# Kernel optimization log

Measured on AMD Instinct MI355X. Metric: run time of the kernel, lower is better.

The kernel has to match this reference:

```python
import jax
import jax.numpy as jnp
from jax import lax
import numpy as np

D_MODEL = 1024
BATCH = 32
SEQ = 2048
DEPTH = 2
DEC_BATCH = 16
DEC_SEQ = 2048

N_META = 16
W_A = 512
A_BLOCKS = 8
A_BLOCK = W_A // A_BLOCKS
CONV_W = 4
LRU_C = 8.0
W_B = 512
RWKV_HEADS = 8
RWKV_HD = W_B // RWKV_HEADS
LORA_W = 64
LORA_A = 64
LORA_G = 128
B_COLS = 3 * W_B + 2 * LORA_W + 2 * LORA_A + LORA_G
RWKV_GN_EPS = 64e-5
W_C = 512
HGRN_HEADS = 4
HGRN_HD = W_C // HGRN_HEADS
HGRN_CHUNK = 16
RET_HEADS = 4
RET_DK = 64
RET_DV = 128
RET_QK = RET_HEADS * RET_DK
W_D = RET_HEADS * RET_DV
RET_CHUNK = 128
ROPE_BASE = 10000.0
N_BRANCH = 4
W_BRANCH = 512
IN_SIZES = (W_A, W_A, B_COLS, W_C, 2 * W_C, W_C, W_C, RET_QK, RET_QK, W_D, W_D, N_BRANCH * D_MODEL)
N_IN = 2 * W_A + B_COLS + 5 * W_C + 2 * RET_QK + 2 * W_D + N_BRANCH * D_MODEL
N_EXPERTS = 16
D_FF_EXPERT = 2 * D_MODEL
EC_CAPACITY = 2
ALPHA = (2 * DEPTH) ** 0.25
BETA = (8 * DEPTH) ** -0.25
LN_EPS = 1e-5
NORM_EPS = 1e-6


def split_last(u, sizes):
    offs = [int(o) for o in np.cumsum(sizes)[:-1]]
    return jnp.split(u, offs, axis=-1)


def flip_t(t):
    return jnp.flip(t, axis=1)


def layer_norm(x, g, b):
    xf = x.astype(jnp.float32)
    mu = jnp.mean(xf, -1, keepdims=True)
    var = jnp.mean(jnp.square(xf - mu), -1, keepdims=True)
    y = (xf - mu) * lax.rsqrt(var + LN_EPS) * g.astype(jnp.float32) + b.astype(jnp.float32)
    return y.astype(x.dtype)


def head_group_norm(y, eps):
    yf = y.astype(jnp.float32)
    mu = jnp.mean(yf, -1, keepdims=True)
    var = jnp.mean(jnp.square(yf - mu), -1, keepdims=True)
    return (yf - mu) * lax.rsqrt(var + eps)


def head_rms_norm(y, eps):
    yf = y.astype(jnp.float32)
    return yf * lax.rsqrt(jnp.mean(jnp.square(yf), -1, keepdims=True) + eps)


def to_chunks(t, c):
    bn, l, h, x = t.shape
    return t.reshape(bn, l // c, c, h, x).transpose(1, 0, 3, 2, 4).astype(jnp.float32)


def from_chunks(o):
    nc, bn, h, c, x = o.shape
    return o.transpose(1, 0, 3, 2, 4).reshape(bn, nc * c, h, x)


def linear_recurrence(a, b):
    def combine(e1, e2):
        a1, b1 = e1
        a2, b2 = e2
        return a1 * a2, a2 * b1 + b2
    _, h = lax.associative_scan(combine, (a, b), axis=1)
    return h


def rglru_branch(xa, gate, conv_w, conv_b, wr, br, wi, bi, lam):
    bn, l, _ = xa.shape
    xp = jnp.pad(xa, ((0, 0), (CONV_W // 2, CONV_W - 1 - CONV_W // 2), (0, 0)))
    xc = conv_b + sum(xp[:, j:j + l] * conv_w[j] for j in range(CONV_W))
    xb = xc.reshape(bn, l, A_BLOCKS, A_BLOCK)
    h = jnp.zeros((bn, l, W_A), jnp.float32)
    for d in range(2):
        r = jax.nn.sigmoid(jnp.einsum('blgi,gij->blgj', xb, wr[d]).reshape(bn, l, W_A) + br[d])
        i = jax.nn.sigmoid(jnp.einsum('blgi,gij->blgj', xb, wi[d]).reshape(bn, l, W_A) + bi[d])
        log_a = -LRU_C * jax.nn.softplus(-lam[d].astype(jnp.float32)) * r.astype(jnp.float32)
        a = jnp.exp(log_a)
        b = jnp.sqrt(-jnp.expm1(2.0 * log_a)) * (i * xc).astype(jnp.float32)
        if d == 0:
            h = h + linear_recurrence(a, b)
        else:
            h = h + flip_t(linear_recurrence(flip_t(a), flip_t(b)))
    return (jax.nn.gelu(gate.astype(jnp.float32)) * h).astype(xa.dtype)


def rwkv7_scan(r, w, k, v, kk, a):
    bn, l, h, n = r.shape

    def step(s, inp):
        r_t, w_t, k_t, v_t, kk_t, a_t = inp
        sa = jnp.einsum('bhij,bhj->bhi', s, kk_t)
        s = (s * w_t[:, :, None, :] - sa[..., None] * (kk_t * a_t)[:, :, None, :]
             + v_t[..., None] * k_t[:, :, None, :])
        return s, jnp.einsum('bhij,bhj->bhi', s, r_t)

    xs = tuple(jnp.swapaxes(t, 0, 1) for t in (r, w, k, v, kk, a))
    s0 = jnp.zeros((bn, h, n, n), jnp.float32)
    _, y = lax.scan(step, s0, xs)
    return jnp.swapaxes(y, 0, 1)


def rwkv7_branch(cols, mu, w0, w2, a0, a2, g2, k_k, k_a, r_k, lnx_g, lnx_b):
    bn, l, _ = cols.shape
    f32 = jnp.float32
    xp = jnp.pad(cols, ((0, 0), (1, 1), (0, 0)))
    cols = cols + mu * (0.5 * (xp[:, :-2] + xp[:, 2:]) - cols)
    r, k, v, wdn, adn, gdn = split_last(cols, (W_B, W_B, W_B, 2 * LORA_W, 2 * LORA_A, LORA_G))

    def hs(t):
        return t.reshape(bn, l, RWKV_HEADS, RWKV_HD).astype(f32)

    kk = hs(k * k_k)
    kk = kk / jnp.maximum(jnp.sqrt(jnp.sum(jnp.square(kk), -1, keepdims=True)), 1e-12)
    wdn = wdn.reshape(bn, l, 2, LORA_W)
    adn = adn.reshape(bn, l, 2, LORA_A)
    rh, vh = hs(r), hs(v)
    rk = r_k.reshape(RWKV_HEADS, RWKV_HD).astype(f32)
    y = jnp.zeros((bn, l, RWKV_HEADS, RWKV_HD), f32)
    bonus = jnp.zeros_like(y)
    for d in range(2):
        w_log = -jax.nn.softplus(-(w0[d] + jnp.tanh(wdn[:, :, d]) @ w2[d]).astype(f32)) - 0.5
        decay = hs(jnp.exp(-jnp.exp(w_log)))
        a = jax.nn.sigmoid(a0[d] + adn[:, :, d] @ a2[d])
        kd = k * (1.0 + (a - 1.0) * k_a)
        ah, kh = hs(a), hs(kd)
        if d == 0:
            y = y + rwkv7_scan(rh, decay, kh, vh, kk, ah)
        else:
            y = y + flip_t(rwkv7_scan(flip_t(rh), flip_t(decay), flip_t(kh), flip_t(vh),
                                      flip_t(kk), flip_t(ah)))
        bonus = bonus + jnp.sum(rh * kh * rk, -1, keepdims=True) * vh
    g = jnp.einsum('blr,rw->blw', jax.nn.sigmoid(gdn), g2).astype(f32)
    yn = head_group_norm(y, RWKV_GN_EPS).reshape(bn, l, W_B) * lnx_g + lnx_b
    return ((yn + bonus.reshape(bn, l, W_B)) * g).astype(cols.dtype)


def gla_chunk_scan(q, k, v, logf):
    bn, l, h, dk = q.shape
    dv = v.shape[-1]
    c = HGRN_CHUNK
    mask = jnp.tril(jnp.ones((c, c), bool))[:, :, None]

    def step(s, inp):
        q_c, k_c, v_c, lf_c = inp
        bcum = jnp.cumsum(lf_c, axis=-2)
        diff = bcum[:, :, :, None, :] - bcum[:, :, None, :, :]
        dec = jnp.exp(jnp.where(mask, diff, -jnp.inf))
        att = jnp.einsum('bhid,bhijd,bhjd->bhij', q_c, dec, k_c)
        o = (jnp.einsum('bhij,bhje->bhie', att, v_c)
             + jnp.einsum('bhid,bhde->bhie', q_c * jnp.exp(bcum), s))
        b_last = bcum[:, :, -1:, :]
        s = (jnp.exp(b_last[:, :, 0, :])[..., None] * s
             + jnp.einsum('bhjd,bhje->bhde', k_c * jnp.exp(b_last - bcum), v_c))
        return s, o

    s0 = jnp.zeros((bn, h, dk, dv), jnp.float32)
    _, o = lax.scan(step, s0, (to_chunks(q, c), to_chunks(k, c), to_chunks(v, c), to_chunks(logf, c)))
    return from_chunks(o)


def hgrn2_branch(q, f2, i, g, lb, norm_g):
    bn, l, _ = q.shape
    f32 = jnp.float32

    def hs(t):
        return t.reshape(bn, l, HGRN_HEADS, HGRN_HD)

    qh = hs(jax.nn.silu(q.astype(f32)) * HGRN_HD ** -0.5)
    ih = hs(i.astype(f32))
    f2 = f2.astype(f32).reshape(bn, l, 2, W_C)
    log_lb, log_1m_lb = jnp.log(lb), jnp.log1p(-lb)
    o = jnp.zeros((bn, l, HGRN_HEADS, HGRN_HD), f32)
    for d in range(2):
        fr = f2[:, :, d]
        logf = hs(jnp.logaddexp(log_lb, log_1m_lb + jax.nn.log_sigmoid(fr)))
        kh = hs((1.0 - lb) * jax.nn.sigmoid(-fr))
        if d == 0:
            o = o + gla_chunk_scan(qh, kh, ih, logf)
        else:
            o = o + flip_t(gla_chunk_scan(flip_t(qh), flip_t(kh), flip_t(ih), flip_t(logf)))
    on = head_rms_norm(o, NORM_EPS).reshape(bn, l, W_C) * norm_g
    return (on * jax.nn.silu(g.astype(f32))).astype(q.dtype)


def rotary(x, pos):
    half = x.shape[-1] // 2
    inv = ROPE_BASE ** (-jnp.arange(half, dtype=jnp.float32) / half)
    ang = pos.astype(jnp.float32)[:, None] * inv
    cos, sin = jnp.cos(ang)[:, None, :], jnp.sin(ang)[:, None, :]
    xf = x.astype(jnp.float32)
    x1, x2 = xf[..., :half], xf[..., half:]
    return jnp.concatenate([x1 * cos - x2 * sin, x1 * sin + x2 * cos], -1).astype(x.dtype)


def retention_chunk_scan(q, k, v, log_gamma):
    c = RET_CHUNK
    bn, lp, h, dk = q.shape
    dv = v.shape[-1]
    idx = jnp.arange(c, dtype=jnp.float32)
    rel = idx[:, None] - idx[None, :]
    dmat = jnp.where(rel >= 0, jnp.exp(jnp.maximum(rel, 0.0) * log_gamma[:, None, None]), 0.0)
    xi = jnp.exp((idx + 1.0) * log_gamma[:, None])[..., None]
    zeta = jnp.exp((c - 1.0 - idx) * log_gamma[:, None])[..., None]
    g_c = jnp.exp(c * log_gamma)[:, None, None]

    def step(state, inp):
        q_c, k_c, v_c = inp
        att = jnp.einsum('bhid,bhjd->bhij', q_c, k_c) * dmat
        o = (jnp.einsum('bhij,bhje->bhie', att, v_c)
             + jnp.einsum('bhid,bhde->bhie', q_c, state) * xi)
        state = g_c * state + jnp.einsum('bhjd,bhje->bhde', k_c * zeta, v_c)
        return state, o

    s0 = jnp.zeros((bn, h, dk, dv), jnp.float32)
    _, o = lax.scan(step, s0, (to_chunks(q, c), to_chunks(k, c), to_chunks(v, c)))
    return from_chunks(o)
# ... rest of the reference not shown
```

## Files before the change

kernel.hip:

```cpp
#include <hip/hip_runtime.h>
#include <cstdio>
#include <cstdint>
#include <cstddef>

#define LAS __attribute__((address_space(3)))
typedef unsigned short bf16_t;
typedef short bf16x8 __attribute__((ext_vector_type(8)));
typedef float f32x4 __attribute__((ext_vector_type(4)));
typedef float f32x2 __attribute__((ext_vector_type(2)));
typedef unsigned u32x4 __attribute__((ext_vector_type(4)));
typedef unsigned u32x2 __attribute__((ext_vector_type(2)));

constexpr int D = 1024, LSEQ = 2064, NSEQ = 48, NTOK = NSEQ * LSEQ, NMETA = 16, SEQ = 2048, NSEQ0 = 32, TOK0 = NSEQ0 * LSEQ;
constexpr int N_IN = 11136, NLAYER = 2;
constexpr int N1 = 2560, N2 = 3072, NG = 1536, NM = 4096;
constexpr int NE = 16, DFF = 2048, CAP0 = 8256, CAP1 = 4128, EVALID = CAP0 + CAP1, EROWS = 12544, ETILES = EROWS / 256;
constexpr int NTILE_M = NTOK / 256;
static_assert(NTOK % 256 == 0, "token tiling");
constexpr float ALPHA = 1.41421356237f;
constexpr int NTHREADS = 512, NWAVES = 8;
constexpr int LDS_BYTES = 147456;
constexpr int LDS_MISC = LDS_BYTES - 64;

constexpr int U1_AX = 0, U1_R = 512, U1_K = 1024, U1_V = 1536, U1_WDN = 2048, U1_ADN = 2176, U1_GDN = 2304;
constexpr int U2_CQ = 0, U2_CF = 512, U2_CI = 1536, U2_DQ = 2048, U2_DK = 2304, U2_DV = 2560;

constexpr size_t al256(size_t x) { return (x + 255) & ~(size_t)255; }
constexpr size_t WS_CTL = 0, CTL_BYTES = 65536;
constexpr size_t WS_AFF = WS_CTL + CTL_BYTES;
constexpr size_t WS_INV = WS_AFF + al256((size_t)NTOK * 16 * 4);
constexpr size_t WS_STOK = WS_INV + al256((size_t)NTOK * 16 * 4);
constexpr size_t WS_SGATE = WS_STOK + al256((size_t)NE * EROWS * 4);
constexpr size_t WS_HIST = WS_SGATE + al256((size_t)NE * EROWS * 4);
constexpr size_t WS_BON = WS_HIST + al256((size_t)3 * 32 * 1024 * 4);
constexpr size_t WS_G2T = WS_BON + al256((size_t)NTOK * 16 * 4);
constexpr size_t WS_LB = WS_G2T + al256((size_t)2 * 512 * 128 * 2);
constexpr size_t WS_RW2T = WS_LB + al256((size_t)2 * 512 * 4);
constexpr size_t WS_LRUT = WS_RW2T + al256((size_t)2 * 2 * 2 * 512 * 64 * 2);
constexpr size_t WS_HBUF = WS_LRUT + al256((size_t)2 * 2 * 2 * 8 * 64 * 64 * 2);
constexpr size_t WS_W1T = WS_HBUF + al256((size_t)NTOK * D * 2);
constexpr size_t WS_W2T = WS_W1T + al256((size_t)2 * N1 * D * 2);
constexpr size_t WS_WGT = WS_W2T + al256((size_t)2 * N2 * D * 2);
constexpr size_t WS_WMT = WS_WGT + al256((size_t)2 * NG * D * 2);
constexpr size_t WS_WBT = WS_WMT + al256((size_t)2 * NM * D * 2);
constexpr size_t WS_WOT = WS_WBT + al256((size_t)2 * 4 * D * 512 * 2);
constexpr size_t WS_R = WS_WOT + al256((size_t)2 * D * D * 2);
constexpr size_t SZ_TD2 = (size_t)NTOK * D * 2;
constexpr size_t R_BR = WS_R;
constexpr size_t R_U = WS_R + 2 * SZ_TD2;
constexpr size_t R_PB = R_U;
constexpr size_t R_MERGED = WS_R;
constexpr size_t R_H8 = WS_R;
constexpr size_t OUT_HIN8 = SZ_TD2;
constexpr float WM_SCALE = 32.0f;
constexpr float W13_SCALE = 32.0f, W2_SCALE = 64.0f;
constexpr size_t R_X1 = R_U;
constexpr size_t R_WEXP = WS_R;
constexpr size_t SZ_W13 = (size_t)NE * 4096 * D * 2, SZ_W2E = (size_t)NE * D * DFF * 2;
constexpr size_t R_YE = R_WEXP + SZ_W13 + SZ_W2E;
constexpr size_t SZ_YE = (size_t)NE * EROWS * D * 2;
constexpr size_t R_HE = R_YE + SZ_YE;
constexpr size_t SZ_HE = (size_t)8 * EROWS * DFF * 2;
constexpr size_t WS_END_A = R_U + (size_t)NTOK * N2 * 2;
constexpr size_t WS_END_B = R_HE + SZ_HE;
constexpr size_t WS_END = WS_END_A > WS_END_B ? WS_END_A : WS_END_B;

constexpr int CW_BAR = 0;
constexpr int CW_CNT = 4096;
constexpr int CW_TIE = 4160;

__device__ __forceinline__ float bf2f(bf16_t v) { return __uint_as_float(((unsigned)v) << 16); }
typedef __bf16 bf16n2 __attribute__((ext_vector_type(2)));
__device__ __forceinline__ unsigned pk2(float lo, float hi) { const f32x2 v = {lo, hi}; return __builtin_bit_cast(unsigned, __builtin_convertvector(v, bf16n2)); }
__device__ __forceinline__ bf16_t f2bf(float f) { return (bf16_t)(pk2(f, 0.f) & 0xffffu); }
__device__ __forceinline__ unsigned pk4_fp8(float a, float b, float c, float d) { int p = __builtin_amdgcn_cvt_pk_fp8_f32(a, b, 0, false); p = __builtin_amdgcn_cvt_pk_fp8_f32(c, d, p, true); return (unsigned)p; }
__device__ __forceinline__ float sigmoidf_(float x) { return __builtin_amdgcn_rcpf(1.0f + __expf(-x)); }
__device__ __forceinline__ float siluf_(float x) { return x * __builtin_amdgcn_rcpf(1.0f + __expf(-x)); }
__device__ __forceinline__ float gelu_tanh_(float x) { const float u = 1.5957691216f * (x + 0.044715f * x * x * x); return x * __builtin_amdgcn_rcpf(1.0f + __expf(-u)); }
__device__ __forceinline__ float softplusf_(float x) { return fmaxf(x, 0.f) + log1pf(__expf(-fabsf(x))); }
__device__ __forceinline__ float dppx(float v, int sel) {
    const int x = __float_as_int(v); int r;
    if (sel == 0) r = __builtin_amdgcn_update_dpp(0, x, 0xB1, 0xF, 0xF, true);
    else if (sel == 1) r = __builtin_amdgcn_update_dpp(0, x, 0x4E, 0xF, 0xF, true);
    else if (sel == 2) r = __builtin_amdgcn_update_dpp(0, x, 0x141, 0xF, 0xF, true);
    else r = __builtin_amdgcn_update_dpp(0, x, 0x140, 0xF, 0xF, true);
    return __int_as_float(r);
}
typedef unsigned u32x2_pl __attribute__((ext_vector_type(2)));
__device__ __forceinline__ float rows_sum(float v) {
    const unsigned x = __float_as_uint(v);
    const u32x2_pl a = __builtin_amdgcn_permlane16_swap(x, x, false, false);
    const float s = __uint_as_float(a[0]) + __uint_as_float(a[1]);
    const unsigned y = __float_as_uint(s);
    const u32x2_pl b = __builtin_amdgcn_permlane32_swap(y, y, false, false);
    return __uint_as_float(b[0]) + __uint_as_float(b[1]);
}
__device__ __forceinline__ float wave_sum(float v) {
    v += dppx(v, 0); v += dppx(v, 1); v += dppx(v, 2); v += dppx(v, 3);
    return rows_sum(v);
}

#define XB_TMO      128
#define XB_XCNT(j)  (256  + 64 * (j))
#define XB_XSUB(j)  (1280 + 64 * (j))
#define XB_XGEN(j)  (2304 + 64 * (j))
#define XB_TOP      3328
#define XB_TOPGEN   3392
#define XCD_BAR_WORDS 3456
#define XB_SPIN_CAP (1u << 23)
__device__ __forceinline__ unsigned xb_ld(unsigned* p)              { return __hip_atomic_load(p, __ATOMIC_RELAXED, __HIP_MEMORY_SCOPE_AGENT); }
__device__ __forceinline__ unsigned xb_add(unsigned* p, unsigned v) { return __hip_atomic_fetch_add(p, v, __ATOMIC_RELAXED, __HIP_MEMORY_SCOPE_AGENT); }
__device__ __forceinline__ unsigned xb_xcc_id() { return (unsigned)__builtin_amdgcn_s_getreg((3 << 11) | 20) & 0xFu; }
#define XB_SPIN(cond, bar) do { unsigned _sp = 0; while (cond) { __builtin_amdgcn_s_sleep(1); \
    if ((++_sp & 255u) == 0u) { if (xb_ld(&(bar)[XB_TMO])) break; if (_sp > XB_SPIN_CAP) { atomicAdd(&(bar)[XB_TMO], 1u); break; } } } } while (0)
struct XcdBarrier { unsigned* bar; unsigned x; volatile LAS unsigned* st; };
__device__ __forceinline__ XcdBarrier xcd_barrier_post(unsigned* bar, volatile LAS unsigned* st) {
    XcdBarrier b; b.bar = bar; b.x = xb_xcc_id(); b.st = st;
    if (threadIdx.x == 0) st[2] = xb_add(&bar[XB_XCNT(b.x)], 1u);
    return b;
}
__device__ __forceinline__ void xcd_barrier_complete(unsigned* bar, unsigned x, unsigned& nloc, unsigned& nx) {
    const unsigned G = gridDim.x * gridDim.y * gridDim.z;
    unsigned sum, cnt, mine, sp = 0u;
    for (;;) {
        sum = 0u; cnt = 0u; mine = 0u;
#pragma unroll
        for (unsigned j = 0; j < 16; ++j) { const unsigned c = xb_ld(&bar[XB_XCNT(j)]); sum += c; cnt += (c > 0u) ? 1u : 0u; mine = (j == x) ? c : mine; }
        if (sum == G) break;
        __builtin_amdgcn_s_sleep(1);
        if ((++sp & 255u) == 0u) { if (xb_ld(&bar[XB_TMO])) break; if (sp > XB_SPIN_CAP) { atomicAdd(&bar[XB_TMO], 1u); break; } }
    }
    nloc = mine > 0u ? mine : 1u; nx = cnt > 0u ? cnt : 1u;
}
__device__ __forceinline__ void xcd_barrier(const XcdBarrier& b) {
    asm volatile("s_waitcnt vmcnt(0)" ::: "memory");
    __syncthreads();
// ... 321 lines not shown
#pragma unroll
    for (int j = 0; j < 8; ++j) { const int kk = a + 8 * j; tile[b * 65 + kk] = (col >= 0) ? src[(size_t)(k0 + kk) * ld_src + col] : 0.f; }
    __syncthreads();
#pragma unroll
    for (int j = 0; j < 8; ++j) { const int nn = a + 8 * j; dst[(size_t)(n0 + nn) * ldd + k0 + b] = f2bf(tile[nn * 65 + b]); }
    __syncthreads();
}
template <class ColMap>
__device__ __forceinline__ void tr_strip(const Frame& F, const float* src, size_t ld_src, bf16_t* dst, size_t ldd, int n0, int k0, const ColMap& cm) {
    LAS float* tile = (LAS float*)F.lds;
    const int a = F.tid >> 6, b = F.tid & 63;
    const int col = cm(n0 + b);
    float v[32];
#pragma unroll
    for (int j = 0; j < 32; ++j) v[j] = (col >= 0) ? src[(size_t)(k0 + a + 8 * j) * ld_src + col] : 0.f;
#pragma unroll
    for (int j = 0; j < 32; ++j) tile[b * 257 + a + 8 * j] = v[j];
    __syncthreads();
#pragma unroll
    for (int j = 0; j < 8; ++j) { const int nn = a + 8 * j;
#pragma unroll
        for (int m = 0; m < 2; ++m) { const int kk = 2 * b + 128 * m; *(unsigned*)(dst + (size_t)(n0 + nn) * ldd + k0 + kk) = pk2(tile[nn * 257 + kk], tile[nn * 257 + kk + 1]); } }
    __syncthreads();
}
template <class ColMap>
__device__ __forceinline__ void tr_strip8m(const Frame& F, const float* src, size_t ld_src, unsigned char* dst, size_t ldd, int n0, int k0, const ColMap& cm, float scale) {
    LAS float* tile = (LAS float*)F.lds;
    const int a = F.tid >> 6, b = F.tid & 63; const int col = cm(n0 + b);
    float v[32];
#pragma unroll
    for (int j = 0; j < 32; ++j) v[j] = src[(size_t)(k0 + a + 8 * j) * ld_src + col];
#pragma unroll
    for (int j = 0; j < 32; ++j) tile[b * 257 + a + 8 * j] = v[j] * scale;
    __syncthreads();
#pragma unroll
    for (int j = 0; j < 8; ++j) { const int nn = a + 8 * j; const LAS float* tp = tile + nn * 257 + 4 * b;
        *(unsigned*)(dst + (size_t)(n0 + nn) * ldd + k0 + 4 * b) = pk4_fp8(tp[0], tp[1], tp[2], tp[3]); }
    __syncthreads();
}
__device__ __forceinline__ void tr_strip8(const Frame& F, const float* src, size_t ld_src, unsigned char* dst, size_t ldd, int n0, int k0, int coff, float scale) {
    LAS float* tile = (LAS float*)F.lds;
    const int a = F.tid >> 6, b = F.tid & 63;
    float v[32];
#pragma unroll
    for (int j = 0; j < 32; ++j) v[j] = src[(size_t)(k0 + a + 8 * j) * ld_src + coff + n0 + b];
#pragma unroll
    for (int j = 0; j < 32; ++j) tile[b * 257 + a + 8 * j] = v[j] * scale;
    __syncthreads();
#pragma unroll
    for (int j = 0; j < 8; ++j) { const int nn = a + 8 * j; const LAS float* tp = tile + nn * 257 + 4 * b;
        *(unsigned*)(dst + (size_t)(n0 + nn) * ldd + k0 + 4 * b) = pk4_fp8(tp[0], tp[1], tp[2], tp[3]); }
    __syncthreads();
}
struct CmId { int off; __device__ __forceinline__ int operator()(int n) const { return off + n; } };
struct CmW1 { __device__ __forceinline__ int operator()(int n) const { return n < 512 ? n : (n < 2432 ? n + 512 : -1); } };
struct CmW2 { __device__ __forceinline__ int operator()(int n) const { return n < 2048 ? 2944 + n : 3456 + n; } };
struct CmWG { __device__ __forceinline__ int operator()(int n) const { return n < 512 ? 512 + n : (n < 1024 ? 4480 + n : 5504 + n); } };
struct CmWM { __device__ __forceinline__ int operator()(int n) const { const int pn = n >> 8, c = n & 255, bj = c >> 7, wc = (c >> 5) & 3, nn = (c >> 4) & 1, fq = (c >> 2) & 3, j = c & 3;
        return 7040 + (2 * bj + nn) * 1024 + 64 * pn + 16 * wc + 4 * fq + j; } };

__device__ __forceinline__ void phase_prep_weights(const Frame& F0) {
    Frame F = F0; { size_t z_ = 0; asm volatile("" : "+v"(F.tid), "+v"(F.lane), "+s"(z_), "+s"(F.bid), "+s"(F.G), "+s"(F.wave)); F.ws = F0.ws + z_; F.out = F0.out + z_; }
    for (int job = F.bid; job < 2 * 912; job += F.G) {
        const int li = job / 912; int j = job - li * 912;
        const float* win = F.in[I_WIN] + (size_t)li * D * N_IN;
        if (j < 160) { tr_strip(F, win, N_IN, (bf16_t*)(F.ws + WS_W1T) + (size_t)li * N1 * D, D, (j >> 2) * 64, (j & 3) * 256, CmW1()); continue; } j -= 160;
        if (j < 192) { tr_strip(F, win, N_IN, (bf16_t*)(F.ws + WS_W2T) + (size_t)li * N2 * D, D, (j >> 2) * 64, (j & 3) * 256, CmW2()); continue; } j -= 192;
        if (j < 96) { tr_strip(F, win, N_IN, (bf16_t*)(F.ws + WS_WGT) + (size_t)li * NG * D, D, (j >> 2) * 64, (j & 3) * 256, CmWG()); continue; } j -= 96;
        if (j < 256) { tr_strip8m(F, win, N_IN, (unsigned char*)(F.ws + WS_WMT) + (size_t)li * NM * D, D, (j >> 2) * 64, (j & 3) * 256, CmWM(), WM_SCALE); continue; } j -= 256;
        if (j < 128) { const int nb = j >> 5, r = j & 31;
            tr_strip(F, F.in[I_WBR] + ((size_t)li * 4 + nb) * 512 * D, D, (bf16_t*)(F.ws + WS_WBT) + ((size_t)li * 4 + nb) * D * 512, 512, (r >> 1) * 64, (r & 1) * 256, CmId{0}); continue; } j -= 128;
        if (j < 64) { tr_strip(F, F.in[I_WOUT] + (size_t)li * D * D, D, (bf16_t*)(F.ws + WS_WOT) + (size_t)li * D * D, D, (j >> 2) * 64, (j & 3) * 256, CmId{0}); continue; } j -= 64;
        tr_tile(F, F.in[I_G2] + (size_t)li * 128 * 512, 512, (bf16_t*)(F.ws + WS_G2T) + (size_t)li * 512 * 128, 128, (j >> 1) * 64, (j & 1) * 64, CmId{0});
    }
    for (int job = F.bid; job < 128; job += F.G) {
        if (job < 64) { const int li = job >> 5, d = (job >> 4) & 1, m = (job >> 3) & 1, nt = job & 7;
            tr_tile(F, F.in[m ? I_A2 : I_W2] + ((size_t)li * 2 + d) * 64 * 512, 512, (bf16_t*)(F.ws + WS_RW2T) + (((size_t)li * 2 + d) * 2 + m) * 512 * 64, 64, nt * 64, 0, CmId{0});
        } else { const int j = job - 64, li = j >> 5, d = (j >> 4) & 1, m = (j >> 3) & 1, g = j & 7;
            tr_tile(F, F.in[m ? I_WI : I_WR] + (((size_t)li * 2 + d) * 8 + g) * 64 * 64, 64, (bf16_t*)(F.ws + WS_LRUT) + ((((size_t)li * 2 + d) * 2 + m) * 8 + g) * 64 * 64, 64, 0, 0, CmId{0}); }
    }
    if (F.bid == 0) { float* lb = (float*)(F.ws + WS_LB); const float* h = F.in[I_HLB];
        for (int c = F.tid; c < 512; c += NTHREADS) { lb[c] = 0.f; lb[512 + c] = 1.0f / (1.0f + expf(h[c] - h[512 + c])); } }
}
__device__ __forceinline__ void phase_prep_experts(const Frame& F0, int li) {
    Frame F = F0; { size_t z_ = 0; asm volatile("" : "+v"(F.tid), "+v"(F.lane), "+s"(z_), "+s"(F.bid), "+s"(F.G), "+s"(F.wave)); F.ws = F0.ws + z_; F.out = F0.out + z_; }
    const int nskip = (4 * NTILE_M > F.G && F.G > 64) ? (4 * NTILE_M) % F.G : 0;
    if (F.bid < nskip) return;
    for (int job = F.bid - nskip; job < NE * 384; job += F.G - nskip) {
        const int e = job / 384; int j = job - e * 384;
        if (j < 256) { const int nt = j >> 2, ks = j & 3, p = nt >> 2, r = nt & 3, which = r >> 1, nsub = r & 1;
            const float* src = F.in[which ? I_EW3 : I_EW1] + ((size_t)li * NE + e) * D * DFF;
            const int n0 = 64 * nt;
            tr_strip8(F, src, DFF, (unsigned char*)F.out + (size_t)e * 4096 * D, D, n0, ks * 256, 128 * p + 64 * nsub - n0, W13_SCALE);
        } else { j -= 256;
            tr_strip8(F, F.in[I_EW2] + ((size_t)li * NE + e) * DFF * D, D, (unsigned char*)F.out + (size_t)NE * 4096 * D + (size_t)e * D * DFF, DFF, (j >> 3) * 64, (j & 7) * 256, 0, W2_SCALE); }
    }
}

__device__ __forceinline__ void ln_stats(const float (&x)[16], float& mu, float& rstd) {
    float s = 0.f;
#pragma unroll
    for (int i = 0; i < 16; ++i) s += x[i];
    mu = wave_sum(s) * (1.0f / 1024.0f);
    float q = 0.f;
#pragma unroll
    for (int i = 0; i < 16; ++i) { const float dlt = x[i] - mu; q += dlt * dlt; }
    rstd = rsqrtf(wave_sum(q) * (1.0f / 1024.0f) + 1e-5f);
}
__device__ __forceinline__ void ld16_f32(const float* p, int lane, float (&x)[16]) {
#pragma unroll
    for (int j = 0; j < 2; ++j) { const f32x4 a = *(const f32x4*)(p + 512 * j + 8 * lane), b = *(const f32x4*)(p + 512 * j + 8 * lane + 4);
#pragma unroll
        for (int i = 0; i < 4; ++i) { x[8 * j + i] = a[i]; x[8 * j + 4 + i] = b[i]; } }
}
__device__ __forceinline__ void ld16_bf16(const bf16_t* p, int lane, float (&x)[16]) {
#pragma unroll
    for (int j = 0; j < 2; ++j) { const u32x4 a = *(const u32x4*)(p + 512 * j + 8 * lane); const unsigned w[4] = {a.x, a.y, a.z, a.w};
#pragma unroll
        for (int i = 0; i < 4; ++i) { x[8 * j + 2 * i] = bf2f((bf16_t)(w[i] & 0xffffu)); x[8 * j + 2 * i + 1] = bf2f((bf16_t)(w[i] >> 16)); } }
}
__device__ __forceinline__ void unpack16(const u32x4 (&a)[2], float (&x)[16]) {
#pragma unroll
    for (int j = 0; j < 2; ++j) { const unsigned w[4] = {a[j].x, a[j].y, a[j].z, a[j].w};
#pragma unroll
        for (int i = 0; i < 4; ++i) { x[8 * j + 2 * i] = bf2f((bf16_t)(w[i] & 0xffffu)); x[8 * j + 2 * i + 1] = bf2f((bf16_t)(w[i] >> 16)); } }
}
__device__ __forceinline__ void ldraw16(const bf16_t* p, int lane, u32x4 (&a)[2]) { a[0] = __builtin_nontemporal_load((const u32x4*)(p + 8 * lane)); a[1] = __builtin_nontemporal_load((const u32x4*)(p + 512 + 8 * lane)); }
__device__ __forceinline__ void st16_bf16(bf16_t* p, int lane, const float (&x)[16]) {
#pragma unroll
    for (int j = 0; j < 2; ++j) { u32x4 w; w.x = pk2(x[8 * j], x[8 * j + 1]); w.y = pk2(x[8 * j + 2], x[8 * j + 3]); w.z = pk2(x[8 * j + 4], x[8 * j + 5]); w.w = pk2(x[8 * j + 6], x[8 * j + 7]);
        *(u32x4*)(p + 512 * j + 8 * lane) = w; }
}
__device__ __forceinline__ void st16_fp8(unsigned char* p, int lane, const float (&x)[16]) {
#pragma unroll
    for (int j = 0; j < 2; ++j) { u32x2 w8; w8.x = pk4_fp8(x[8 * j], x[8 * j + 1], x[8 * j + 2], x[8 * j + 3]); w8.y = pk4_fp8(x[8 * j + 4], x[8 * j + 5], x[8 * j + 6], x[8 * j + 7]); *(u32x2*)(p + 512 * j + 8 * lane) = w8; }
}
__device__ __forceinline__ void st16_f32(float* p, int lane, const float (&x)[16]) {
#pragma unroll
    for (int j = 0; j < 2; ++j) { *(f32x4*)(p + 512 * j + 8 * lane) = (f32x4){x[8 * j], x[8 * j + 1], x[8 * j + 2], x[8 * j + 3]}; *(f32x4*)(p + 512 * j + 8 * lane + 4) = (f32x4){x[8 * j + 4], x[8 * j + 5], x[8 * j + 6], x[8 * j + 7]}; }
}
__device__ __forceinline__ void ln_apply(float (&x)[16], float mu, float rstd, const float (&gg)[16], const float (&bb)[16]) {
#pragma unroll
    for (int i = 0; i < 16; ++i) x[i] = (x[i] - mu) * rstd * gg[i] + bb[i];
}

__device__ __forceinline__ void phase_embed(const Frame& F0) {
    Frame F = F0; { size_t z_ = 0; asm volatile("" : "+v"(F.tid), "+v"(F.lane), "+s"(z_), "+s"(F.bid), "+s"(F.G), "+s"(F.wave)); F.ws = F0.ws + z_; F.out = F0.out + z_; }
    const int gw = F.bid * NWAVES + F.wave, nw = F.G * NWAVES;
    float gg[16], bb[16]; ld16_f32(F.in[I_LNEG], F.lane, gg); ld16_f32(F.in[I_LNEB], F.lane, bb);
    for (int row0 = gw; row0 < NTOK; row0 += 2 * nw) {
        float xs[2][16];
#pragma unroll
        for (int j = 0; j < 2; ++j) { const int row = row0 + j * nw; if (row < NTOK) { const int s = row / LSEQ, t = row - s * LSEQ;
            const float* src = (t < NMETA) ? F.in[I_META] + (size_t)t * D : ((s < NSEQ0) ? F.in[I_XP] + ((size_t)s * SEQ + (t - NMETA)) * D : F.in[I_XS] + ((size_t)(s - NSEQ0) * SEQ + (t - NMETA)) * D);
            ld16_f32(src, F.lane, xs[j]); } }
#pragma unroll
        for (int j = 0; j < 2; ++j) { const int row = row0 + j * nw; if (row < NTOK) {
            float mu, rstd; ln_stats(xs[j], mu, rstd); ln_apply(xs[j], mu, rstd, gg, bb);
            st16_bf16(F.hbuf() + (size_t)row * D, F.lane, xs[j]); st16_fp8((unsigned char*)F.out + OUT_HIN8 + (size_t)row * D, F.lane, xs[j]); } }
    }
}

__device__ __forceinline__ void phase_ln1_router(const Frame& F0, int li) {
    Frame F = F0; { size_t z_ = 0; asm volatile("" : "+v"(F.tid), "+v"(F.lane), "+s"(z_), "+s"(F.bid), "+s"(F.G), "+s"(F.wave)); F.ws = F0.ws + z_; F.out = F0.out + z_; }
    LAS float* RW = (LAS float*)F.lds;
    LAS unsigned* hl0 = (LAS unsigned*)(F.lds + 65536);
    for (int i = F.tid; i < 32 * 512; i += NTHREADS) hl0[i] = 0u;
    const float* router = F.in[I_ROUTER] + (size_t)li * D * NE;
    for (int i = F.tid; i < D * NE; i += NTHREADS) RW[(i & 15) * D + (i >> 4)] = router[i];
    { unsigned* hist = (unsigned*)(F.ws + WS_HIST); for (int i = F.bid * NTHREADS + F.tid; i < 2 * 32 * 1024; i += F.G * NTHREADS) hist[32 * 1024 + i] = 0u;
      if (F.bid == 0 && F.tid < 64) { unsigned* ctl = (unsigned*)(F.ws + WS_CTL); ctl[CW_CNT + F.tid] = 0u; ctl[CW_TIE + F.tid] = 0u; }
      int* stok = (int*)(F.ws + WS_STOK); float* sg = (float*)(F.ws + WS_SGATE);
      for (int i = F.bid * NTHREADS + F.tid; i < NE * (EROWS - EVALID); i += F.G * NTHREADS) { const int e = i / (EROWS - EVALID), r = EVALID + i % (EROWS - EVALID); stok[e * EROWS + r] = 0; sg[e * EROWS + r] = 0.f; } }
    __syncthreads();
    const bf16_t* X1 = (const bf16_t*)(F.ws + R_X1); float* aff = (float*)(F.ws + WS_AFF);
    float gg[16], bb[16]; ld16_f32(F.in[I_LN1G] + (size_t)li * D, F.lane, gg); ld16_f32(F.in[I_LN1B] + (size_t)li * D, F.lane, bb);
    const int gw = F.bid * NWAVES + F.wave, nw = F.G * NWAVES;
    for (int row0 = gw; row0 < NTOK; row0 += 4 * nw) {
// ... 570 lines not shown
            o = mfma16(__builtin_bit_cast(bf16x8, xv), __builtin_bit_cast(bf16x8, ya), o);
#pragma unroll
            for (int ks = 0; ks < NKS; ++ks) { u32x4 xs; xs.x = pk2(Sacc[2 * ks][0], Sacc[2 * ks][1]); xs.y = pk2(Sacc[2 * ks][2], Sacc[2 * ks][3]); xs.z = pk2(Sacc[2 * ks + 1][0], Sacc[2 * ks + 1][1]); xs.w = pk2(Sacc[2 * ks + 1][2], Sacc[2 * ks + 1][3]);
                const u32x2 q0 = *(const LAS u32x2*)(QT + (r0 + fr) * QS + 32 * ks + 4 * fq), q1 = *(const LAS u32x2*)(QT + (r0 + fr) * QS + 32 * ks + 16 + 4 * fq);
                u32x4 yq; yq.x = q0.x; yq.y = q0.y; yq.z = q1.x; yq.w = q1.y;
                o = mfma16(__builtin_bit_cast(bf16x8, xs), __builtin_bit_cast(bf16x8, yq), o); }
            { const int tau = tau0 + r0 + fr, t = d ? (LSEQ - 1 - tau) : tau; u32x2 ov; ov.x = pk2(o[0], o[1]); ov.y = pk2(o[2], o[3]);
              *(u32x2*)(oout + (rowbase + t) * ldy + ocol + 16 * w + 4 * fq) = ov; }
#pragma unroll
            for (int dt = 0; dt < NDT; ++dt) { const f32x4 dc = *(const LAS f32x4*)(DEC + g * DK + 16 * dt + 4 * fq);
                const u32x2 kb = *(const LAS u32x2*)(KBT + (16 * dt + fr) * TS + r0 + 4 * fq); u32x4 xk; xk.x = kb.x; xk.y = kb.y; xk.z = 0u; xk.w = 0u;
                Sacc[dt] = mfma16(__builtin_bit_cast(bf16x8, xk), __builtin_bit_cast(bf16x8, xv), Sacc[dt] * dc); }
        }
        __syncthreads();
    }
}
__device__ __forceinline__ void phase_scan2(const Frame& F0, int li) {
    Frame F = F0; { size_t z_ = 0; asm volatile("" : "+v"(F.tid), "+v"(F.lane), "+s"(z_), "+s"(F.bid), "+s"(F.G), "+s"(F.wave)); F.ws = F0.ws + z_; F.out = F0.out + z_; }
    for (int task = F.bid; task < 768; task += F.G) {
        const int k = task % 384, s = k >> 3, hd = (k >> 1) & 3, d = k & 1;
                if (task < 384) gla_task<128>(F, li, s, hd, d); else gla_task<64>(F, li, s, hd, d);
    }
}
__device__ __forceinline__ void phase_post2(const Frame& F0, int li) {
    Frame F = F0; { size_t z_ = 0; asm volatile("" : "+v"(F.tid), "+v"(F.lane), "+s"(z_), "+s"(F.bid), "+s"(F.G), "+s"(F.wave)); F.ws = F0.ws + z_; F.out = F0.out + z_; }
    const int lane = F.lane; bf16_t* BR = F.br(); const bf16_t* BRX = F.brx();
    { unsigned* hist = (unsigned*)(F.ws + WS_HIST); for (int i = F.bid * NTHREADS + F.tid; i < 32 * 1024; i += F.G * NTHREADS) hist[i] = 0u; }
    const float* ng = F.in[I_HNG] + (size_t)li * 512 + 8 * lane;
    float g8[8];
#pragma unroll
    for (int i = 0; i < 8; ++i) g8[i] = ng[i];
    const int gw = F.bid * NWAVES + F.wave, nw = F.G * NWAVES;
    for (int row0 = gw; row0 < NTOK; row0 += 4 * nw) {
        u32x4 A[4][2], B[4][2];
#pragma unroll
        for (int j = 0; j < 4; ++j) { const int row = row0 + j * nw; if (row < NTOK) {
#pragma unroll
            for (int sec = 0; sec < 2; ++sec) { A[j][sec] = __builtin_nontemporal_load((const u32x4*)(BR + (size_t)row * 2048 + 1024 + 512 * sec + 8 * lane)); B[j][sec] = __builtin_nontemporal_load((const u32x4*)(BRX + (size_t)row * 1024 + 512 * sec + 8 * lane)); } } }
#pragma unroll
        for (int j = 0; j < 4; ++j) { const int row = row0 + j * nw; if (row < NTOK) {
#pragma unroll
            for (int sec = 0; sec < 2; ++sec) {
                const unsigned aw[4] = {A[j][sec].x, A[j][sec].y, A[j][sec].z, A[j][sec].w}, bw[4] = {B[j][sec].x, B[j][sec].y, B[j][sec].z, B[j][sec].w}; float o[8];
#pragma unroll
                for (int i = 0; i < 4; ++i) { o[2 * i] = bf2f((bf16_t)(aw[i] & 0xffffu)) + bf2f((bf16_t)(bw[i] & 0xffffu)); o[2 * i + 1] = bf2f((bf16_t)(aw[i] >> 16)) + bf2f((bf16_t)(bw[i] >> 16)); }
                float sm = 0.f;
                if (sec == 1) {
#pragma unroll
                    for (int i = 0; i < 8; ++i) sm += o[i];
                    sm += dppx(sm, 0); sm += dppx(sm, 1); sm += dppx(sm, 2); sm += dppx(sm, 3);
                    sm *= (1.0f / 128.0f); }
                float q = 0.f;
#pragma unroll
                for (int i = 0; i < 8; ++i) { o[i] -= sm; q += o[i] * o[i]; }
                q += dppx(q, 0); q += dppx(q, 1); q += dppx(q, 2); q += dppx(q, 3);
                const float rs = rsqrtf(q * (1.0f / 128.0f) + 1e-6f);
#pragma unroll
                for (int i = 0; i < 8; ++i) o[i] = o[i] * rs * (sec == 0 ? g8[i] : 1.0f);
                u32x4 wv; wv.x = pk2(o[0], o[1]); wv.y = pk2(o[2], o[3]); wv.z = pk2(o[4], o[5]); wv.w = pk2(o[6], o[7]);
                *(u32x4*)(BR + (size_t)row * 2048 + 1024 + 512 * sec + 8 * lane) = wv; } } }
    }
}

constexpr int NPL = 17, NPHASE = 1 + NLAYER * NPL;
__global__ void __launch_bounds__(NTHREADS, 2) mega(Args args) {
    extern __shared__ __attribute__((aligned(16))) unsigned char lds_raw[];
    Frame F; F.in = args.in; F.out = args.out; F.ws = args.ws; F.lds = (LAS unsigned char*)lds_raw; F.ldsg = lds_raw;
    F.tid = threadIdx.x; F.lane = F.tid & 63; F.wave = __builtin_amdgcn_readfirstlane(F.tid >> 6); F.G = gridDim.x; F.bid = blockIdx.x;
    const int lo = args.ph_lo, hi = args.ph_hi;
    const bool single = (hi - lo) > 1;
    volatile LAS unsigned* misc = (volatile LAS unsigned*)(F.lds + LDS_MISC);
    if (F.tid < 8) misc[F.tid] = 0u;
    __syncthreads();
    XcdBarrier bar; bar.bar = (unsigned*)(F.ws + WS_CTL) + CW_BAR; bar.x = 0; bar.st = misc;
    if (single) bar = xcd_barrier_post((unsigned*)(F.ws + WS_CTL) + CW_BAR, misc);
#ifndef PH_MASK
#define PH_MASK 0xFFFFFFu
#endif
#define PHON(o) (((PH_MASK) >> (o)) & 1u)
#ifndef DUP_MASK
#define DUP_MASK 0u
#endif
#define DUPN(o) (1 + (int)(((DUP_MASK) >> (o)) & 1u))
#define IN(k) (lo <= (k) && (k) < hi)
#define SEAM(k) do { if (IN(k) && IN((k) + 1)) xcd_barrier(bar); } while (0)
    LAS unsigned char* glds = F.lds;
    if (PHON(20) && IN(0)) { phase_prep_weights(F); phase_embed(F); }
    SEAM(0);
    if (single) {
        if (F.tid == 0) { unsigned ok = ((F.G & 7) == 0) ? 1u : 0u;
            for (int j = 0; j < 16; ++j) { const unsigned cj = xb_ld(bar.bar + XB_XCNT(j)); if (j < 8 ? (cj != (unsigned)F.G / 8u) : (cj != 0u)) ok = 0u; }
            const unsigned r = misc[2]; misc[3] = (ok && bar.x < 8u && r < (unsigned)F.G / 8u) ? (r * 8u + bar.x) : (unsigned)F.bid; }
        __syncthreads();
        F.bid = __builtin_amdgcn_readfirstlane((int)misc[3]);
    }
    for (int li = 0; li < NLAYER; ++li) {
        const int pb = 1 + li * NPL;
        for (int rep = 0; rep < DUPN(0); ++rep) if (PHON(0) && IN(pb + 0)) { Frame Fq = F; { size_t z_ = 0; asm volatile("" : "+s"(z_), "+s"(Fq.bid), "+s"(Fq.G)); Fq.ws = F.ws + z_; Fq.out = F.out + z_; } const Frame& F = Fq;
            SchedPlain S; S.T.init(NTILE_M, N1 / 256, F.G, F.bid); S.A = (const char*)F.hbuf(); S.B = (const char*)(F.ws + WS_W1T + (size_t)li * N1 * D * 2); S.astep = (size_t)256 * D * 2; S.bstep = (size_t)256 * D * 2;
            EpiStoreBf16 E; E.O0 = E.O1 = E.O2 = E.O3 = F.ubuf(); E.ldo = N1;
            pg8::gemm_phase<EpiStoreBf16, SchedPlain, false>(glds, D, D, D, S, E); }
        SEAM(pb + 0);
        for (int rep = 0; rep < DUPN(1); ++rep) if (PHON(1) && IN(pb + 1)) phase_scan1(F, li);
        SEAM(pb + 1);
        if (PHON(2) && IN(pb + 2)) phase_post1(F, li);
        SEAM(pb + 2);
        for (int rep = 0; rep < DUPN(3); ++rep) if (PHON(3) && IN(pb + 3)) { Frame Fq = F; { size_t z_ = 0; asm volatile("" : "+s"(z_), "+s"(Fq.bid), "+s"(Fq.G)); Fq.ws = F.ws + z_; Fq.out = F.out + z_; } const Frame& F = Fq;
            SchedPlain S; S.T.init(NTILE_M, N2 / 256, F.G, F.bid); S.A = (const char*)F.hbuf(); S.B = (const char*)(F.ws + WS_W2T + (size_t)li * N2 * D * 2); S.astep = (size_t)256 * D * 2; S.bstep = (size_t)256 * D * 2;
            EpiStoreBf16 E; E.O0 = E.O1 = E.O2 = E.O3 = F.ubuf(); E.ldo = N2;
            pg8::gemm_phase<EpiStoreBf16, SchedPlain, false>(glds, D, D, D, S, E); }
        SEAM(pb + 3);
        for (int rep = 0; rep < DUPN(4); ++rep) if (PHON(4) && IN(pb + 4)) phase_scan2(F, li);
        SEAM(pb + 4);
        if (PHON(5) && IN(pb + 5)) phase_post2(F, li);
        SEAM(pb + 5);
        if (PHON(6) && IN(pb + 6)) { Frame Fq = F; { size_t z_ = 0; asm volatile("" : "+s"(z_), "+s"(Fq.bid), "+s"(Fq.G)); Fq.ws = F.ws + z_; Fq.out = F.out + z_; } const Frame& F = Fq;
            SchedPlain S; S.T.init(NTILE_M, NG / 256, F.G, F.bid); S.A = (const char*)F.hbuf(); S.B = (const char*)(F.ws + WS_WGT + (size_t)li * NG * D * 2); S.astep = (size_t)256 * D * 2; S.bstep = (size_t)256 * D * 2;
            EpiGate E; E.BR = F.br();
            pg8::gemm_phase<EpiGate, SchedPlain, false>(glds, D, D, D, S, E); }
        SEAM(pb + 6);
        for (int rep = 0; rep < DUPN(7); ++rep) if (PHON(7) && IN(pb + 7)) { Frame Fq = F; { size_t z_ = 0; asm volatile("" : "+s"(z_), "+s"(Fq.bid), "+s"(Fq.G)); Fq.ws = F.ws + z_; Fq.out = F.out + z_; } const Frame& F = Fq;
            SchedP S; S.T.init(NTILE_M, 16, F.G, F.bid); S.A = (const char*)F.br(); S.B = (const char*)(F.ws + WS_WBT + (size_t)li * 4 * D * 512 * 2);
            EpiStoreBf16 E; E.O0 = F.pb(0); E.O1 = F.pb(1); E.O2 = F.pb(2); E.O3 = F.pb(3); E.ldo = D;
            pg8::gemm_phase<EpiStoreBf16, SchedP, false>(glds, 512, 2048, 512, S, E); }
        SEAM(pb + 7);
        for (int rep = 0; rep < DUPN(8); ++rep) if (PHON(8) && IN(pb + 8)) { Frame Fq = F; { size_t z_ = 0; asm volatile("" : "+s"(z_), "+s"(Fq.bid), "+s"(Fq.G)); Fq.ws = F.ws + z_; Fq.out = F.out + z_; } const Frame& F = Fq;
            SchedPlain S; S.T.init(NTILE_M, NM / 256, F.G, F.bid); S.A = (const char*)F.out + OUT_HIN8; S.B = (const char*)(F.ws + WS_WMT + (size_t)li * NM * D); S.astep = (size_t)256 * D; S.bstep = (size_t)256 * D;
            EpiMerge E; E.PB0 = F.pb(0); E.PB1 = F.pb(1); E.PB2 = F.pb(2); E.PB3 = F.pb(3); E.MG = (bf16_t*)(F.ws + R_MERGED);
            pg8::gemm_phase<EpiMerge, SchedPlain, false, true>(glds, D / 2, D / 2, D / 2, S, E); }
        SEAM(pb + 8);
        if (PHON(9) && IN(pb + 9) && ((F.bid & 1) == 0)) phase_prep_experts(F, li);
        for (int rep = 0; rep < DUPN(9); ++rep) if (PHON(9) && IN(pb + 9)) { Frame Fq = F; { size_t z_ = 0; asm volatile("" : "+s"(z_), "+s"(Fq.bid), "+s"(Fq.G)); Fq.ws = F.ws + z_; Fq.out = F.out + z_; } const Frame& F = Fq;
            SchedPlain S; S.T.init(NTILE_M, D / 256, F.G, F.bid); S.A = (const char*)(F.ws + R_MERGED); S.B = (const char*)(F.ws + WS_WOT + (size_t)li * D * D * 2); S.astep = (size_t)256 * D * 2; S.bstep = (size_t)256 * D * 2;
            EpiOut E; E.H = F.hbuf(); E.X1 = (bf16_t*)(F.ws + R_X1);
            pg8::gemm_phase<EpiOut, SchedPlain, false>(glds, D, D, D, S, E); }
        if (PHON(9) && IN(pb + 9) && ((F.bid & 1) == 1)) phase_prep_experts(F, li);
        SEAM(pb + 9);
        if (PHON(10) && IN(pb + 10)) phase_ln1_router(F, li);
        SEAM(pb + 10);
        for (int p = 1; p < 4; ++p) { if (PHON(11) && IN(pb + 10 + p)) phase_topk(F, p); SEAM(pb + 10 + p); }
        for (int rnd = 0; rnd < 1; ++rnd) {
            for (int rep = 0; rep < DUPN(15); ++rep) if (PHON(15) && IN(pb + 14 + 2 * rnd)) { Frame Fq = F; { size_t z_ = 0; asm volatile("" : "+s"(z_), "+s"(Fq.bid), "+s"(Fq.G)); Fq.ws = F.ws + z_; Fq.out = F.out + z_; } const Frame& F = Fq;
                SchedE1 S; S.T.init(NE * ETILES, 16, F.G, F.bid); S.A = (const char*)(F.ws + R_H8); S.B = (const char*)F.out; S.stok = (const int*)(F.ws + WS_STOK); S.e0 = 0;
                EpiSwiglu E; E.HE = (unsigned char*)(F.ws + R_HE);
                pg8::gemm_phase<EpiSwiglu, SchedE1, true, true>(glds, D / 2, D / 2, D / 2, S, E); }
            SEAM(pb + 14 + 2 * rnd);
            for (int rep = 0; rep < DUPN(16); ++rep) if (PHON(16) && IN(pb + 15 + 2 * rnd)) { Frame Fq = F; { size_t z_ = 0; asm volatile("" : "+s"(z_), "+s"(Fq.bid), "+s"(Fq.G)); Fq.ws = F.ws + z_; Fq.out = F.out + z_; } const Frame& F = Fq;
                SchedE2 S; S.T.init(NE * ETILES, 4, F.G, F.bid); S.A = (const char*)(F.ws + R_HE); S.B = (const char*)F.out + (size_t)NE * 4096 * D; S.e0 = 0;
                EpiScale E; E.YE = (bf16_t*)(F.ws + R_YE); E.SG = (const float*)(F.ws + WS_SGATE);
                pg8::gemm_phase<EpiScale, SchedE2, false, true>(glds, DFF / 2, DFF / 2, DFF / 2, S, E); }
            SEAM(pb + 15 + 2 * rnd);
        }
        if (PHON(19) && IN(pb + 16)) phase_combine(F, li);
        SEAM(pb + 16);
    }
}

#ifndef MK_SINGLE
#define MK_SINGLE 1
#endif
extern "C" void kernel_launch(void* const* d_in, const int* in_sizes, int n_in, void* d_out, int out_size, void* d_ws, size_t ws_size, hipStream_t stream) {
    static int grid = 0;
    if (grid == 0) {
        if (n_in != 37 || in_sizes[0] != NSEQ0 * SEQ * D || out_size != NSEQ * SEQ * D || ws_size < WS_END) {
            fprintf(stderr, "kernel_launch: unexpected shapes: n_in %d in0 %d out %d ws %zu (need %zu); nothing launched\n", n_in, n_in > 0 ? in_sizes[0] : -1, out_size, ws_size, (size_t)WS_END); grid = -1; return; }
        int dev = 0, cus = 0, per_cu = 0;
        if (hipGetDevice(&dev) != hipSuccess || hipDeviceGetAttribute(&cus, hipDeviceAttributeMultiprocessorCount, dev) != hipSuccess) { grid = -1; return; }
        if (hipFuncSetAttribute((const void*)mega, hipFuncAttributeMaxDynamicSharedMemorySize, LDS_BYTES) != hipSuccess) { fprintf(stderr, "kernel_launch: hipFuncSetAttribute failed\n"); grid = -1; return; }
        if (hipOccupancyMaxActiveBlocksPerMultiprocessor(&per_cu, (const void*)mega, NTHREADS, LDS_BYTES) != hipSuccess || per_cu < 1) fprintf(stderr, "kernel_launch: occupancy query reports %d\n", per_cu);
        (void)hipGetLastError();
        grid = cus;
    }
    if (grid < 0) return;
    if (hipMemsetAsync((char*)d_ws + WS_CTL, 0, CTL_BYTES, stream) != hipSuccess) return;
    Args a{};
    for (int i = 0; i < 37; ++i) a.in[i] = (const float*)d_in[i];
    a.out = (float*)d_out; a.ws = (unsigned char*)d_ws;
#if MK_SINGLE
    a.ph_lo = 0; a.ph_hi = NPHASE;
    hipLaunchKernelGGL(mega, dim3(grid), dim3(NTHREADS), LDS_BYTES, stream, a);
#else
    for (int p = 0; p < NPHASE; ++p) { a.ph_lo = p; a.ph_hi = p + 1; hipLaunchKernelGGL(mega, dim3(grid), dim3(NTHREADS), LDS_BYTES, stream, a); }
#endif
}
```

Measured before the change: 13.32 ms.

## Spread expert weight transposition across GEMM phase tails to fill idle blocks

Expert weight preparation (transpose and fp8 quantization of W1/W3/W2) was previously done only alongside the output projection phase. It is now split into job ranges that run after each of the earlier mixer GEMM phases, on blocks left idle by the tile-count remainder. The W13 buffer moves to a new offset in the output buffer so it does not clash with the int8 activations stored there. The cost is more complex scheduling and a risk of adding work to phases that were not actually idle.

```diff
diff --git a/kernel.hip b/kernel.hip
--- a/kernel.hip
+++ b/kernel.hip
@@ -52,6 +52,9 @@
 constexpr size_t R_MERGED = WS_R;
 constexpr size_t R_H8 = WS_R;
 constexpr size_t OUT_HIN8 = SZ_TD2;
+constexpr size_t OUT_W13 = OUT_HIN8 + (size_t)NTOK * D;
+constexpr size_t OUT_W2 = (size_t)NE * 4096 * D;
+static_assert(OUT_W13 + (size_t)NE * 4096 * D <= (size_t)NSEQ * SEQ * D * 4, "W13t must fit in d_out");
 constexpr float WM_SCALE = 32.0f;
 constexpr float W13_SCALE = 32.0f, W2_SCALE = 64.0f;
 constexpr size_t R_X1 = R_U;
@@ -539,18 +542,18 @@
     if (F.bid == 0) { float* lb = (float*)(F.ws + WS_LB); const float* h = F.in[I_HLB];
         for (int c = F.tid; c < 512; c += NTHREADS) { lb[c] = 0.f; lb[512 + c] = 1.0f / (1.0f + expf(h[c] - h[512 + c])); } }
 }
-__device__ __forceinline__ void phase_prep_experts(const Frame& F0, int li) {
+__device__ __forceinline__ void phase_prep_experts(const Frame& F0, int li, int jlo, int jhi, int units) {
     Frame F = F0; { size_t z_ = 0; asm volatile("" : "+v"(F.tid), "+v"(F.lane), "+s"(z_), "+s"(F.bid), "+s"(F.G), "+s"(F.wave)); F.ws = F0.ws + z_; F.out = F0.out + z_; }
-    const int nskip = (4 * NTILE_M > F.G && F.G > 64) ? (4 * NTILE_M) % F.G : 0;
+    const int nskip = (units > F.G && F.G > 64) ? units % F.G : 0;
     if (F.bid < nskip) return;
-    for (int job = F.bid - nskip; job < NE * 384; job += F.G - nskip) {
-        const int e = job / 384; int j = job - e * 384;
+    for (int job = jlo + F.bid - nskip; job < jhi; job += F.G - nskip) {
+        const bool is13 = job < NE * 256; const int e = is13 ? (job >> 8) : ((job - NE * 256) >> 7); int j = is13 ? (job & 255) : 256 + ((job - NE * 256) & 127);
         if (j < 256) { const int nt = j >> 2, ks = j & 3, p = nt >> 2, r = nt & 3, which = r >> 1, nsub = r & 1;
             const float* src = F.in[which ? I_EW3 : I_EW1] + ((size_t)li * NE + e) * D * DFF;
             const int n0 = 64 * nt;
-            tr_strip8(F, src, DFF, (unsigned char*)F.out + (size_t)e * 4096 * D, D, n0, ks * 256, 128 * p + 64 * nsub - n0, W13_SCALE);
+            tr_strip8(F, src, DFF, (unsigned char*)F.out + OUT_W13 + (size_t)e * 4096 * D, D, n0, ks * 256, 128 * p + 64 * nsub - n0, W13_SCALE);
         } else { j -= 256;
-            tr_strip8(F, F.in[I_EW2] + ((size_t)li * NE + e) * DFF * D, D, (unsigned char*)F.out + (size_t)NE * 4096 * D + (size_t)e * D * DFF, DFF, (j >> 3) * 64, (j & 7) * 256, 0, W2_SCALE); }
+            tr_strip8(F, F.in[I_EW2] + ((size_t)li * NE + e) * DFF * D, D, (unsigned char*)F.out + OUT_W2 + (size_t)e * D * DFF, DFF, (j >> 3) * 64, (j & 7) * 256, 0, W2_SCALE); }
     }
 }
 
@@ -1287,6 +1290,11 @@
 #define DUP_MASK 0u
 #endif
 #define DUPN(o) (1 + (int)(((DUP_MASK) >> (o)) & 1u))
+#define CJ_A1 1130
+#define CJ_A2 2230
+#define CJ_G  3658
+#define CJ_P  4074
+#define CJ_M  4096
 #define IN(k) (lo <= (k) && (k) < hi)
 #define SEAM(k) do { if (IN(k) && IN((k) + 1)) xcd_barrier(bar); } while (0)
     LAS unsigned char* glds = F.lds;
@@ -1305,6 +1313,7 @@
             SchedPlain S; S.T.init(NTILE_M, N1 / 256, F.G, F.bid); S.A = (const char*)F.hbuf(); S.B = (const char*)(F.ws + WS_W1T + (size_t)li * N1 * D * 2); S.astep = (size_t)256 * D * 2; S.bstep = (size_t)256 * D * 2;
             EpiStoreBf16 E; E.O0 = E.O1 = E.O2 = E.O3 = F.ubuf(); E.ldo = N1;
             pg8::gemm_phase<EpiStoreBf16, SchedPlain, false>(glds, D, D, D, S, E); }
+        if (PHON(0) && IN(pb + 0)) phase_prep_experts(F, li, 0, CJ_A1, NTILE_M * (N1 / 256));
         SEAM(pb + 0);
         for (int rep = 0; rep < DUPN(1); ++rep) if (PHON(1) && IN(pb + 1)) phase_scan1(F, li);
         SEAM(pb + 1);
@@ -1314,6 +1323,7 @@
             SchedPlain S; S.T.init(NTILE_M, N2 / 256, F.G, F.bid); S.A = (const char*)F.hbuf(); S.B = (const char*)(F.ws + WS_W2T + (size_t)li * N2 * D * 2); S.astep = (size_t)256 * D * 2; S.bstep = (size_t)256 * D * 2;
             EpiStoreBf16 E; E.O0 = E.O1 = E.O2 = E.O3 = F.ubuf(); E.ldo = N2;
             pg8::gemm_phase<EpiStoreBf16, SchedPlain, false>(glds, D, D, D, S, E); }
+        if (PHON(3) && IN(pb + 3)) phase_prep_experts(F, li, CJ_A1, CJ_A2, NTILE_M * (N2 / 256));
         SEAM(pb + 3);
         for (int rep = 0; rep < DUPN(4); ++rep) if (PHON(4) && IN(pb + 4)) phase_scan2(F, li);
         SEAM(pb + 4);
@@ -1323,35 +1333,38 @@
             SchedPlain S; S.T.init(NTILE_M, NG / 256, F.G, F.bid); S.A = (const char*)F.hbuf(); S.B = (const char*)(F.ws + WS_WGT + (size_t)li * NG * D * 2); S.astep = (size_t)256 * D * 2; S.bstep = (size_t)256 * D * 2;
             EpiGate E; E.BR = F.br();
             pg8::gemm_phase<EpiGate, SchedPlain, false>(glds, D, D, D, S, E); }
+        if (PHON(6) && IN(pb + 6)) phase_prep_experts(F, li, CJ_A2, CJ_G, NTILE_M * (NG / 256));
         SEAM(pb + 6);
         for (int rep = 0; rep < DUPN(7); ++rep) if (PHON(7) && IN(pb + 7)) { Frame Fq = F; { size_t z_ = 0; asm volatile("" : "+s"(z_), "+s"(Fq.bid), "+s"(Fq.G)); Fq.ws = F.ws + z_; Fq.out = F.out + z_; } const Frame& F = Fq;
             SchedP S; S.T.init(NTILE_M, 16, F.G, F.bid); S.A = (const char*)F.br(); S.B = (const char*)(F.ws + WS_WBT + (size_t)li * 4 * D * 512 * 2);
             EpiStoreBf16 E; E.O0 = F.pb(0); E.O1 = F.pb(1); E.O2 = F.pb(2); E.O3 = F.pb(3); E.ldo = D;
             pg8::gemm_phase<EpiStoreBf16, SchedP, false>(glds, 512, 2048, 512, S, E); }
+        if (PHON(7) && IN(pb + 7)) phase_prep_experts(F, li, CJ_G, CJ_P, NTILE_M * 16);
         SEAM(pb + 7);
         for (int rep = 0; rep < DUPN(8); ++rep) if (PHON(8) && IN(pb + 8)) { Frame Fq = F; { size_t z_ = 0; asm volatile("" : "+s"(z_), "+s"(Fq.bid), "+s"(Fq.G)); Fq.ws = F.ws + z_; Fq.out = F.out + z_; } const Frame& F = Fq;
             SchedPlain S; S.T.init(NTILE_M, NM / 256, F.G, F.bid); S.A = (const char*)F.out + OUT_HIN8; S.B = (const char*)(F.ws + WS_WMT + (size_t)li * NM * D); S.astep = (size_t)256 * D; S.bstep = (size_t)256 * D;
             EpiMerge E; E.PB0 = F.pb(0); E.PB1 = F.pb(1); E.PB2 = F.pb(2); E.PB3 = F.pb(3); E.MG = (bf16_t*)(F.ws + R_MERGED);
             pg8::gemm_phase<EpiMerge, SchedPlain, false, true>(glds, D / 2, D / 2, D / 2, S, E); }
+        if (PHON(8) && IN(pb + 8)) phase_prep_experts(F, li, CJ_P, CJ_M, NTILE_M * (NM / 256));
         SEAM(pb + 8);
-        if (PHON(9) && IN(pb + 9) && ((F.bid & 1) == 0)) phase_prep_experts(F, li);
+        if (PHON(9) && IN(pb + 9) && ((F.bid & 1) == 0)) phase_prep_experts(F, li, CJ_M, NE * 384, 4 * NTILE_M);
         for (int rep = 0; rep < DUPN(9); ++rep) if (PHON(9) && IN(pb + 9)) { Frame Fq = F; { size_t z_ = 0; asm volatile("" : "+s"(z_), "+s"(Fq.bid), "+s"(Fq.G)); Fq.ws = F.ws + z_; Fq.out = F.out + z_; } const Frame& F = Fq;
             SchedPlain S; S.T.init(NTILE_M, D / 256, F.G, F.bid); S.A = (const char*)(F.ws + R_MERGED); S.B = (const char*)(F.ws + WS_WOT + (size_t)li * D * D * 2); S.astep = (size_t)256 * D * 2; S.bstep = (size_t)256 * D * 2;
             EpiOut E; E.H = F.hbuf(); E.X1 = (bf16_t*)(F.ws + R_X1);
             pg8::gemm_phase<EpiOut, SchedPlain, false>(glds, D, D, D, S, E); }
-        if (PHON(9) && IN(pb + 9) && ((F.bid & 1) == 1)) phase_prep_experts(F, li);
+        if (PHON(9) && IN(pb + 9) && ((F.bid & 1) == 1)) phase_prep_experts(F, li, CJ_M, NE * 384, 4 * NTILE_M);
         SEAM(pb + 9);
         if (PHON(10) && IN(pb + 10)) phase_ln1_router(F, li);
         SEAM(pb + 10);
         for (int p = 1; p < 4; ++p) { if (PHON(11) && IN(pb + 10 + p)) phase_topk(F, p); SEAM(pb + 10 + p); }
         for (int rnd = 0; rnd < 1; ++rnd) {
             for (int rep = 0; rep < DUPN(15); ++rep) if (PHON(15) && IN(pb + 14 + 2 * rnd)) { Frame Fq = F; { size_t z_ = 0; asm volatile("" : "+s"(z_), "+s"(Fq.bid), "+s"(Fq.G)); Fq.ws = F.ws + z_; Fq.out = F.out + z_; } const Frame& F = Fq;
-                SchedE1 S; S.T.init(NE * ETILES, 16, F.G, F.bid); S.A = (const char*)(F.ws + R_H8); S.B = (const char*)F.out; S.stok = (const int*)(F.ws + WS_STOK); S.e0 = 0;
+                SchedE1 S; S.T.init(NE * ETILES, 16, F.G, F.bid); S.A = (const char*)(F.ws + R_H8); S.B = (const char*)F.out + OUT_W13; S.stok = (const int*)(F.ws + WS_STOK); S.e0 = 0;
                 EpiSwiglu E; E.HE = (unsigned char*)(F.ws + R_HE);
                 pg8::gemm_phase<EpiSwiglu, SchedE1, true, true>(glds, D / 2, D / 2, D / 2, S, E); }
             SEAM(pb + 14 + 2 * rnd);
             for (int rep = 0; rep < DUPN(16); ++rep) if (PHON(16) && IN(pb + 15 + 2 * rnd)) { Frame Fq = F; { size_t z_ = 0; asm volatile("" : "+s"(z_), "+s"(Fq.bid), "+s"(Fq.G)); Fq.ws = F.ws + z_; Fq.out = F.out + z_; } const Frame& F = Fq;
-                SchedE2 S; S.T.init(NE * ETILES, 4, F.G, F.bid); S.A = (const char*)(F.ws + R_HE); S.B = (const char*)F.out + (size_t)NE * 4096 * D; S.e0 = 0;
+                SchedE2 S; S.T.init(NE * ETILES, 4, F.G, F.bid); S.A = (const char*)(F.ws + R_HE); S.B = (const char*)F.out + OUT_W2; S.e0 = 0;
                 EpiScale E; E.YE = (bf16_t*)(F.ws + R_YE); E.SG = (const float*)(F.ws + WS_SGATE);
                 pg8::gemm_phase<EpiScale, SchedE2, false, true>(glds, DFF / 2, DFF / 2, DFF / 2, S, E); }
             SEAM(pb + 15 + 2 * rnd);
```

Result: no change. 13.25 ms (-0.6%).
